# Kernel optimization log

Measured on AMD Instinct MI355X. Metric: run time of the kernel, lower is better.

## Reference

```python
"""One inference step of a 2-layer hybrid streaming encoder trunk (chunk-causal, CHUNK=64).

Layer 0: short gated convolution mixer (LFM2 style) + SwiGLU FFN.
Layer 1: chunked band attention with clipped relative-position bias (U2 style) + SwiGLU FFN.
Every sub-layer is sandwich-normalised: x = x + RMSNorm_post(f(RMSNorm_pre(x))).

Inputs:
  x_prompt  (BATCH, SEQ, D_MODEL)        first SEQ frames of BATCH new streams (positions 0..SEQ-1)
  x_sample  (DEC_BATCH, DEC_SEQ, D_MODEL) next DEC_SEQ frames of DEC_BATCH running streams (positions PAST_LEN..)
  state_conv (N_CONV_LAYERS, DEC_BATCH, CONV_WIDTH-1, D_MODEL)  last 2 conv-input rows per stream
  cache_k, cache_v (N_ATTN_LAYERS, DEC_BATCH, min(BAND_PAST, PAST_LEN), N_HEADS, HEAD_DIM)
      K/V rows of the newest frames the chunk band can still read
  followed by all weights.

Output tuple:
  y_prompt            (BATCH, SEQ, D_MODEL)
  y_sample            (DEC_BATCH, DEC_SEQ, D_MODEL)
  new_state_conv_p    (N_CONV_LAYERS, BATCH, CONV_WIDTH-1, D_MODEL)   last 2 conv-input rows of the prompt
  new_state_conv_s    (N_CONV_LAYERS, DEC_BATCH, CONV_WIDTH-1, D_MODEL) updated conv buffer of the sample group
  new_cache_k_p, new_cache_v_p (N_ATTN_LAYERS, BATCH, min(BAND_PAST, SEQ), N_HEADS, HEAD_DIM)
  new_cache_k_s, new_cache_v_s (N_ATTN_LAYERS, DEC_BATCH, DEC_SEQ, N_HEADS, HEAD_DIM)  new K/V rows
"""
import jax, jax.numpy as jnp
from jax import lax

D_MODEL = 1024
BATCH = 32
SEQ = 2048
DEPTH = 2
DEC_BATCH = 32
DEC_SEQ = 32
PAST_LEN = 1024

CHUNK = 64
N_MIXERS = 2
N_CONV_LAYERS = (DEPTH + 1) // 2
N_ATTN_LAYERS = DEPTH // 2
CONV_WIDTH = 3
N_HEADS = 16
HEAD_DIM = D_MODEL // N_HEADS
PAST_CHUNKS = 8
BAND_PAST = PAST_CHUNKS * CHUNK
BAND = BAND_PAST + CHUNK
MAX_REL_DIST = 128
D_FF = ((8 * D_MODEL + 3 * 256 - 1) // (3 * 256)) * 256
NORM_EPS = 1e-6
NEG_INF = -1e30


def rmsnorm(x, g):
    xf = x.astype(jnp.float32)
    inv = lax.rsqrt(jnp.mean(xf * xf, axis=-1, keepdims=True) + NORM_EPS)
    return (xf * inv * g.astype(jnp.float32)).astype(x.dtype)


def swiglu_ffn(h, w_gate_up, w_down):
    g, u = jnp.split(h @ w_gate_up, 2, axis=-1)
    return (jax.nn.silu(g) * u) @ w_down


def short_conv_mixer(h, conv_buf, w_in, conv_w, w_out):
    b_gate, c_gate, xh = jnp.split(h @ w_in, 3, axis=-1)
    u = c_gate * xh
    u_ext = jnp.concatenate([conv_buf, u], axis=1)
    T = u.shape[1]
    y = conv_w[0] * u_ext[:, 0:T]
    for tap in range(1, CONV_WIDTH):
        y = y + conv_w[tap] * u_ext[:, tap:tap + T]
    out = (b_gate * y) @ w_out
    return out, u_ext[:, -(CONV_WIDTH - 1):]


def _qkv(h, w_qkv):
    B, T, _ = h.shape
    q, k, v = jnp.split(h @ w_qkv, 3, axis=-1)
    shp = (B, T, N_HEADS, HEAD_DIM)
    return q.reshape(shp), k.reshape(shp), v.reshape(shp)


def _rel_bias(table, q_pos, k_pos):
    rel = jnp.clip(q_pos[:, None] - k_pos[None, :], -MAX_REL_DIST, MAX_REL_DIST) + MAX_REL_DIST
    return table[:, rel].astype(jnp.float32)


def _attend(q, k, v, bias, valid):
    s = jnp.einsum('bqhd,bkhd->bhqk', q, k).astype(jnp.float32) * (HEAD_DIM ** -0.5) + bias
    s = jnp.where(valid, s, NEG_INF)
    p = jax.nn.softmax(s, axis=-1)
    return jnp.einsum('bhqk,bkhd->bqhd', p.astype(v.dtype), v)


def chunk_attention_prompt(h, w_qkv, w_o, table):
    B, S, _ = h.shape
    nc = S // CHUNK
    q, k, v = _qkv(h, w_qkv)
    q_chunks = q.reshape(B, nc, CHUNK, N_HEADS, HEAD_DIM)
    pad = ((0, 0), (BAND_PAST, 0), (0, 0), (0, 0))
    k_pad = jnp.pad(k, pad)
    v_pad = jnp.pad(v, pad)
    band_pos = jnp.arange(BAND)
    bias = _rel_bias(table, jnp.arange(CHUNK) + BAND_PAST, band_pos)

    def one_chunk(c):
        q_c = lax.dynamic_index_in_dim(q_chunks, c, axis=1, keepdims=False)
        k_c = lax.dynamic_slice_in_dim(k_pad, c * CHUNK, BAND, axis=1)
        v_c = lax.dynamic_slice_in_dim(v_pad, c * CHUNK, BAND, axis=1)
        valid = (c * CHUNK - BAND_PAST + band_pos) >= 0
        return _attend(q_c, k_c, v_c, bias, valid)

    o = lax.map(one_chunk, jnp.arange(nc))
    o = jnp.moveaxis(o, 0, 1).reshape(B, S, D_MODEL)
    rows = min(BAND_PAST, S)
    return o @ w_o, k[:, S - rows:], v[:, S - rows:]


def chunk_attention_sample(h, cache_k, cache_v, w_qkv, w_o, table):
    B, T, _ = h.shape
    R = cache_k.shape[1]
    q, k, v = _qkv(h, w_qkv)
    k_all = jnp.concatenate([cache_k, k], axis=1)
    v_all = jnp.concatenate([cache_v, v], axis=1)
    bias = _rel_bias(table, R + jnp.arange(T), jnp.arange(R + T))
    o = _attend(q, k_all, v_all, bias, True).reshape(B, T, D_MODEL)
    return o @ w_o, k, v


def setup_inputs(seed: int = 0) -> dict:
    key = jax.random.key(seed)
    ks = jax.random.split(key, 20)
    f32 = jnp.float32

    def nrm(k, shape, scale):
        return jax.random.normal(k, shape, f32) * scale

    kv_rows = min(BAND_PAST, PAST_LEN)
    d_inv = D_MODEL ** -0.5
    return {
        'x_prompt': nrm(ks[0], (BATCH, SEQ, D_MODEL), 1.0),
        'x_sample': nrm(ks[1], (DEC_BATCH, DEC_SEQ, D_MODEL), 1.0),
        'state_conv': nrm(ks[2], (N_CONV_LAYERS, DEC_BATCH, CONV_WIDTH - 1, D_MODEL), 1.0),
        'cache_k': nrm(ks[3], (N_ATTN_LAYERS, DEC_BATCH, kv_rows, N_HEADS, HEAD_DIM), 1.0),
        'cache_v': nrm(ks[4], (N_ATTN_LAYERS, DEC_BATCH, kv_rows, N_HEADS, HEAD_DIM), 1.0),
        'conv_w_in': nrm(ks[5], (N_CONV_LAYERS, D_MODEL, 3 * D_MODEL), d_inv),
        'conv_kernel': nrm(ks[6], (N_CONV_LAYERS, CONV_WIDTH, D_MODEL), CONV_WIDTH ** -0.5),
        'conv_w_out': nrm(ks[7], (N_CONV_LAYERS, D_MODEL, D_MODEL), d_inv),
        'attn_w_qkv': nrm(ks[8], (N_ATTN_LAYERS, D_MODEL, 3 * D_MODEL), d_inv),
        'attn_w_o': nrm(ks[9], (N_ATTN_LAYERS, D_MODEL, D_MODEL), d_inv),
        'attn_rel_bias': nrm(ks[10], (N_ATTN_LAYERS, N_HEADS, 2 * MAX_REL_DIST + 1), 0.5),
        'norm_mix_pre': 1.0 + nrm(ks[11], (DEPTH, D_MODEL), 0.05),
        'norm_mix_post': 1.0 + nrm(ks[12], (DEPTH, D_MODEL), 0.05),
        'norm_ffn_pre': 1.0 + nrm(ks[13], (DEPTH, D_MODEL), 0.05),
        'norm_ffn_post': 1.0 + nrm(ks[14], (DEPTH, D_MODEL), 0.05),
        'ffn_w_gate_up': nrm(ks[15], (DEPTH, D_MODEL, 2 * D_FF), d_inv),
        'ffn_w_down': nrm(ks[16], (DEPTH, D_FF, D_MODEL), D_FF ** -0.5),
    }


def reference(x_prompt, x_sample, state_conv, cache_k, cache_v, conv_w_in, conv_kernel, conv_w_out,
              attn_w_qkv, attn_w_o, attn_rel_bias, norm_mix_pre, norm_mix_post, norm_ffn_pre,
              norm_ffn_post, ffn_w_gate_up, ffn_w_down):
    xp, xs = x_prompt, x_sample
    conv_p, conv_s, kp_l, vp_l, ks_l, vs_l = [], [], [], [], [], []
    for i in range(DEPTH):
        j = i // N_MIXERS
        hp = rmsnorm(xp, norm_mix_pre[i])
        hs = rmsnorm(xs, norm_mix_pre[i])
        if i % N_MIXERS == 0:
            zero_buf = jnp.zeros((xp.shape[0], CONV_WIDTH - 1, D_MODEL), xp.dtype)
            mp, bp = short_conv_mixer(hp, zero_buf, conv_w_in[j], conv_kernel[j], conv_w_out[j])
            ms, bs = short_conv_mixer(hs, state_conv[j], conv_w_in[j], conv_kernel[j], conv_w_out[j])
            conv_p.append(bp)
            conv_s.append(bs)
        else:
            mp, kp, vp = chunk_attention_prompt(hp, attn_w_qkv[j], attn_w_o[j], attn_rel_bias[j])
            ms, kn, vn = chunk_attention_sample(hs, cache_k[j], cache_v[j], attn_w_qkv[j], attn_w_o[j],
                                                attn_rel_bias[j])
            kp_l.append(kp)
            vp_l.append(vp)
            ks_l.append(kn)
            vs_l.append(vn)
        xp = xp + rmsnorm(mp, norm_mix_post[i])
        xs = xs + rmsnorm(ms, norm_mix_post[i])
        fp = swiglu_ffn(rmsnorm(xp, norm_ffn_pre[i]), ffn_w_gate_up[i], ffn_w_down[i])
        fs = swiglu_ffn(rmsnorm(xs, norm_ffn_pre[i]), ffn_w_gate_up[i], ffn_w_down[i])
        xp = xp + rmsnorm(fp, norm_ffn_post[i])
        xs = xs + rmsnorm(fs, norm_ffn_post[i])
    return (xp, xs, jnp.stack(conv_p), jnp.stack(conv_s), jnp.stack(kp_l), jnp.stack(vp_l),
            jnp.stack(ks_l), jnp.stack(vs_l))
```

## Files before the change

kernel.hip:

```cpp
#include <hip/hip_runtime.h>
#include <hip/hip_cooperative_groups.h>
#include <cstdio>
#include <cstdint>
namespace cg = cooperative_groups;
namespace pg8 {
#define PG8_LAS __attribute__((address_space(3)))
typedef unsigned short bf16_t;
typedef short bf16x8 __attribute__((ext_vector_type(8)));
typedef float f32x4 __attribute__((ext_vector_type(4)));
typedef unsigned u32x4 __attribute__((ext_vector_type(4)));
constexpr int BM = 256, BK = 64, HALF = 128, HTB = HALF * BK * 2  , STAGE_BYTES = 8 * HTB, NXCD = 8, WGM = 8;

__host__ __device__ __forceinline__ int lds_byte(int r, int c) { const int st = (r >> 4) * 2 + (c >> 5), rr = r & 15, cc = c & 31, ob = rr * 64 + cc * 2; return st * 1024 + (ob ^ (((ob >> 9) & 1) << 5)); }
__host__ __device__ __forceinline__ void stage_rc(int b, int& R, int& C) { const int st = b / 1024, sb = b % 1024, swz = sb ^ (((sb >> 9) & 1) << 5); R = (st >> 1) * 16 + swz / 64; C = (st & 1) * 32 + (swz % 64) / 2; }
__host__ __device__ __forceinline__ int perm32(int rho) { const int n = rho >> 4, i = rho & 15; return 8 * (i >> 2) + 4 * n + (i & 3); }

struct Unit { int pm, pn; };
struct Gemm { const bf16_t* A; const bf16_t* Bt; int M, N, K; };

struct StaticOrder {
    int nM, nN, nwg, G, c;
    __host__ __device__ void init(int M, int N, int G_, int c_) { nM = M / BM; nN = N / BM; nwg = nM * nN; G = G_; c = c_; }
    __host__ __device__ bool next(int i, Unit& u) const {
        const long L = (long)i * G + c; if (L >= nwg) return false;
// ... 31 lines not shown
            for (int n = 0; n < 2; ++n) bv[bj][n] = bias ? *(const f32x4*)(bias + bcol0 + bj * HALF + 4 * n) : (f32x4){0.f, 0.f, 0.f, 0.f};
#pragma unroll
        for (int ai = 0; ai < 2; ++ai)
#pragma unroll
            for (int m = 0; m < 4; ++m) { bf16_t* rowp = base + (size_t)(row0 + ai * HALF + m * 16) * ldc + col0;
#pragma unroll
                for (int bj = 0; bj < 2; ++bj) { f32x4 v0 = acc[ai][bj][m][0] + bv[bj][0], v1 = acc[ai][bj][m][1] + bv[bj][1];
                    if (ACT == 1) { f32x2 a = gelu_pk((f32x2){v0[0], v0[1]}), b = gelu_pk((f32x2){v0[2], v0[3]}), c = gelu_pk((f32x2){v1[0], v1[1]}), d = gelu_pk((f32x2){v1[2], v1[3]});
                        v0 = (f32x4){a.x, a.y, b.x, b.y}; v1 = (f32x4){c.x, c.y, d.x, d.y}; }
                    v0 = v0 * sc; v1 = v1 * sc; u32x4 w; w.x = cvt_pk_bf16(v0[0], v0[1]); w.y = cvt_pk_bf16(v0[2], v0[3]); w.z = cvt_pk_bf16(v1[0], v1[1]); w.w = cvt_pk_bf16(v1[2], v1[3]);
                    *(u32x4*)(rowp + bj * HALF) = w; } }
    }
};
template <class Epi, class Sched, bool ALIGN_EPI = false, bool SP2 = false>
__device__ __forceinline__ void gemm_phase(PG8_LAS unsigned char* lds, const Gemm g, const Sched& S, const Epi& E) {
    const int tid = threadIdx.x, wid = __builtin_amdgcn_readfirstlane(tid >> 6), lane = tid & 63, wr = wid >> 2, wc = wid & 3, fr = lane & 15, fq = lane >> 4;
    const int K = g.K, nt = K / BK;
    unsigned voffA[2], voffB[2];
#pragma unroll
    for (int i = 0; i < 2; ++i) { int R, C; stage_rc(tid * 16 + i * 8192, R, C); const int Rb = Epi::PERM ? ((R & ~31) + perm32(R & 31)) : R;
        voffA[i] = (unsigned)(R * K + C) * 2u; voffB[i] = (unsigned)(Rb * K + C) * 2u; }
    const size_t kstep = (size_t)(BK * 2);
    const size_t hstep = (size_t)HALF * K * 2;
    const size_t tstep = 2 * hstep;
    const unsigned ldsw = (unsigned)wid * 1024u;
    const int aoff = lds_byte(wr * 64 + fr, fq * 8), boff = lds_byte(wc * 32 + fr, fq * 8);
#define PG8_SA(b, h) (((b) * 2 + (h)) * HTB)
#define PG8_SB(b, h) ((4 + (b) * 2 + (h)) * HTB)
#define PG8_STAGE(bufoff, gbase, voff) do { _Pragma("unroll") for (int _i = 0; _i < 2; ++_i) \
        __builtin_amdgcn_global_load_lds((const unsigned*)((const char*)(gbase) + (voff)[_i]), (PG8_LAS unsigned*)(lds + (bufoff) + ldsw + _i * 8192), 16, 0, 0); } while (0)
#define PG8_LDA(dst, b, h) do { _Pragma("unroll") for (int m = 0; m < 4; ++m) _Pragma("unroll") for (int k = 0; k < 2; ++k) dst[m][k] = *(const PG8_LAS bf16x8*)(lds + PG8_SA(b, h) + aoff + m * 2048 + k * 1024); } while (0)
// ... 105 lines not shown
typedef unsigned u32x2 __attribute__((ext_vector_type(2)));
typedef float f32x4 __attribute__((ext_vector_type(4)));
typedef float f32x16 __attribute__((ext_vector_type(16)));
typedef short bf16x8 __attribute__((ext_vector_type(8)));
typedef short s16x4 __attribute__((ext_vector_type(4)));

constexpr int D = 1024, NB = 32, SEQ = 2048, DB = 32, DS = 32, NH = 16, HD = 64, DFF = 2816;
constexpr int MP = NB * SEQ;
constexpr int MS = DB * DS;
constexpr int M = MP + MS;
constexpr int CROWS = 512;
constexpr float EPS = 1e-6f;
constexpr float LOG2E = 1.4426950408889634f;
constexpr float QSCALE = 0.125f * LOG2E;
constexpr int NWAVES = 8;

constexpr size_t O_Y = 0;
constexpr size_t O_CONVP = (size_t)M * D;
constexpr size_t O_CONVS = O_CONVP + 65536;
constexpr size_t O_KP = O_CONVS + 65536;
constexpr size_t O_VP = O_KP + (size_t)NB * CROWS * D;
constexpr size_t O_KS = O_VP + (size_t)NB * CROWS * D;
constexpr size_t O_VS = O_KS + (size_t)MS * D;
constexpr size_t O_END = O_VS + (size_t)MS * D;

constexpr size_t MiB = 1u << 20;
constexpr size_t WS_WIN = 0, WS_WOUT = 6 * MiB, WS_WGU0 = 8 * MiB, WS_WGU1 = 19 * MiB, WS_WD0 = 30 * MiB, WS_WD1 = 30 * MiB + 5632 * 1024,
                 WS_WQKV = 41 * MiB, WS_WO = 47 * MiB, WS_KC = 50 * MiB, WS_VC = 82 * MiB, WS_CTL = 120 * MiB;
constexpr size_t WS_XN = 128 * MiB, WS_A = 258 * MiB, WS_B = 388 * MiB, WS_C = 518 * MiB, WS_MO = 648 * MiB, WS_O = 128 * MiB  , WS_XR = 778 * MiB, WS_END = 908 * MiB;

// ... 132 lines not shown
                const float inv2 = 1.0f / sqrtf(wave_sum(s2[k]) * (1.f / D) + EPS);
                u32x2* xo = (u32x2*)(XR + (size_t)mm[k] * D) + lane; u32x2* o8 = (u32x2*)(XN + (size_t)mm[k] * D) + lane;
#pragma unroll
                for (int j = 0; j < 4; ++j) { const f32x4 gg = g2[64 * j]; const f32x4 x = xv[k][j];
                    u32x2 wx; wx.x = pk2(x.x, x.y); wx.y = pk2(x.z, x.w); xo[64 * j] = wx;
                    u32x2 w; w.x = pk2(x.x * inv2 * gg.x, x.y * inv2 * gg.y); w.y = pk2(x.z * inv2 * gg.z, x.w * inv2 * gg.w); o8[64 * j] = w; }
            }
        }
    }
}

namespace att {
__device__ __forceinline__ int crow(int i, int h) { return (i & 3) + 8 * (i >> 2) + 4 * h; }
typedef short v4i16_t __attribute__((ext_vector_type(4)));
__device__ __forceinline__ s16x4 vtr(const LAS unsigned char* p) { return __builtin_bit_cast(s16x4, __builtin_amdgcn_ds_read_tr16_b64_v4i16((LAS v4i16_t*)p)); }
struct Item { const bf16_t* q; const bf16_t* kc; const bf16_t* vc; const bf16_t* kn; const bf16_t* vn; bf16_t* o; int nc, kt0, kt1, qpos0, head; };

__device__ __forceinline__ void load_tile(const Item& it, int kt, int lane, bf16x8 (&kf)[4], u32x4 (&vr)[4]) {
    const int r = lane & 31, h = lane >> 5;
    const bf16_t* kp = kt < it.nc ? it.kc + (size_t)kt * 32 * 1024 : it.kn + (size_t)(kt - it.nc) * 32 * 1024;
    const bf16_t* vp = kt < it.nc ? it.vc + (size_t)kt * 32 * 1024 : it.vn + (size_t)(kt - it.nc) * 32 * 1024;
#pragma unroll
    for (int s = 0; s < 4; ++s) kf[s] = *(const bf16x8*)(kp + (size_t)r * 1024 + 16 * s + 8 * h);
#pragma unroll
    for (int i = 0; i < 4; ++i) vr[i] = *(const u32x4*)(vp + (size_t)((lane >> 3) + 8 * i) * 1024 + (lane & 7) * 8);
}

__device__ __forceinline__ void attn_item(const Item& it, LAS unsigned char* vlds, LAS float* tab, const float* table, int lane) {
    const int r = lane & 31, h = lane >> 5;
    asm volatile("s_waitcnt lgkmcnt(0)" ::: "memory");
    for (int i = lane; i < 257; i += 64) tab[i] = table[it.head * 257 + i] * LOG2E;
// ... 51 lines not shown
        w0.x = pk2(p[0], p[1]); w0.y = pk2(p[2], p[3]); w0.z = pk2(p[4], p[5]); w0.w = pk2(p[6], p[7]);
        w1.x = pk2(p[8], p[9]); w1.y = pk2(p[10], p[11]); w1.z = pk2(p[12], p[13]); w1.w = pk2(p[14], p[15]);
        const bf16x8 pf0 = __builtin_bit_cast(bf16x8, w0), pf1 = __builtin_bit_cast(bf16x8, w1);
        asm volatile("s_waitcnt lgkmcnt(0)" ::: "memory");
#pragma unroll
        for (int s = 0; s < 2; ++s) {
            const s16x4 a_lo = vtr(trbase + (16 * s) * 128), a_hi = vtr(trbase + (16 * s + 8) * 128);
            const s16x4 b_lo = vtr(trbase + (16 * s) * 128 + 64), b_hi = vtr(trbase + (16 * s + 8) * 128 + 64);
            const bf16x8 va = __builtin_shufflevector(a_lo, a_hi, 0, 1, 2, 3, 4, 5, 6, 7), vb = __builtin_shufflevector(b_lo, b_hi, 0, 1, 2, 3, 4, 5, 6, 7);
            o0 = __builtin_amdgcn_mfma_f32_32x32x16_bf16(va, s == 0 ? pf0 : pf1, o0, 0, 0, 0);
            o1 = __builtin_amdgcn_mfma_f32_32x32x16_bf16(vb, s == 0 ? pf0 : pf1, o1, 0, 0, 0);
        }
#pragma unroll
        for (int s = 0; s < 4; ++s) { kf[s] = kn_[s]; vr[s] = vn_[s]; }
    }
    lrun += __shfl_xor(lrun, 32);
    const float inv = 1.0f / lrun;
    bf16_t* orow = it.o + (size_t)r * 1024 + 4 * h;
#pragma unroll
    for (int g4 = 0; g4 < 4; ++g4) {
        u32x2 a, b;
        a.x = pk2(o0[4 * g4] * inv, o0[4 * g4 + 1] * inv); a.y = pk2(o0[4 * g4 + 2] * inv, o0[4 * g4 + 3] * inv);
        b.x = pk2(o1[4 * g4] * inv, o1[4 * g4 + 1] * inv); b.y = pk2(o1[4 * g4 + 2] * inv, o1[4 * g4 + 3] * inv);
        *(u32x2*)(orow + 8 * g4) = a; *(u32x2*)(orow + 32 + 8 * g4) = b;
    }
}

constexpr int KROW = 144, KTILE = 64 * KROW, VTILE = 64 * 128, A_K = 0, A_V = 2 * KTILE, A_TAB = A_V + 2 * VTILE, A_SLOT = A_TAB + 1040;
__device__ __forceinline__ void attn_unit(int b, int hh, int cq, const bf16_t* Qg, const bf16_t* Kg, const bf16_t* Vg, bf16_t* Og, const float* table, LAS unsigned char* lds, int tid, int lane, int wave) {
    const int r = lane & 31, h = lane >> 5;
    const int c = 4 * cq + (wave >> 1), half = wave & 1;
    const int j0 = (4 * cq - 8) > 0 ? (4 * cq - 8) : 0, j1 = 4 * cq + 3;
    const size_t rb = (size_t)b * SEQ;
    LAS float* tab = (LAS float*)(lds + A_TAB);
    if (tid < 257) tab[tid] = table[hh * 257 + tid] * LOG2E;
    const int lrow = tid >> 3, lch = tid & 7;
    const bf16_t* kgp = Kg + (rb + lrow) * D + hh * HD + lch * 8; const bf16_t* vgp = Vg + (rb + lrow) * D + hh * HD + lch * 8;
    const int kwoff = A_K + lrow * KROW + lch * 16, vwoff = A_V + lrow * 128 + ((lch ^ (((lrow >> 1) & 1) << 2)) << 4);
    u32x4 kreg = *(const u32x4*)(kgp + (size_t)j0 * 64 * D), vreg = *(const u32x4*)(vgp + (size_t)j0 * 64 * D);
    bf16x8 qf[4];
    const bf16_t* qp = Qg + (rb + 64 * c + 32 * half + r) * D + hh * HD + 8 * h;
#pragma unroll
    for (int s = 0; s < 4; ++s) qf[s] = *(const bf16x8*)(qp + 16 * s);
    *(LAS u32x4*)(lds + kwoff) = kreg; *(LAS u32x4*)(lds + vwoff) = vreg;
    f32x16 o0, o1;
#pragma unroll
    for (int i = 0; i < 16; ++i) { o0[i] = 0.f; o1[i] = 0.f; }
    float mrun = 0.f, lrun = 0.f;
    const int i16 = lane & 15, q4 = i16 >> 2, p4 = i16 & 3, g = (lane >> 4) & 1;
    const int troff = A_V + (4 * h + q4) * 128 + ((32 * g) ^ (((q4 >> 1) & 1) << 6)) + 8 * p4;
    const int kroff = A_K + r * KROW + 16 * h;
    __syncthreads();
    const float cfar = tab[256];
    const int qpos = 64 * c + 32 * half + r;
    for (int j = j0; j <= j1; ++j) {
        const int bufk = ((j - j0) & 1) * KTILE, bufv = ((j - j0) & 1) * VTILE;
        if (j < j1) { kreg = *(const u32x4*)(kgp + (size_t)(j + 1) * 64 * D); vreg = *(const u32x4*)(vgp + (size_t)(j + 1) * 64 * D); }
        if (j >= c - 8 && j <= c) {
            f32x16 p0, p1;
            if (j <= c - 3) {
                const float ci = cfar - mrun;
#pragma unroll
                for (int i = 0; i < 16; ++i) { p0[i] = ci; p1[i] = ci; }
            } else {
                const int d0 = qpos - 64 * j - 4 * h + 128;
#pragma unroll
                for (int i = 0; i < 16; ++i) { int a0 = d0 - (i & 3) - 8 * (i >> 2), a1 = a0 - 32; a0 = a0 < 0 ? 0 : (a0 > 256 ? 256 : a0); a1 = a1 < 0 ? 0 : (a1 > 256 ? 256 : a1);
                    p0[i] = tab[a0] - mrun; p1[i] = tab[a1] - mrun; }
            }
#pragma unroll
            for (int s = 0; s < 4; ++s) {
                const bf16x8 ka = *(const LAS bf16x8*)(lds + bufk + kroff + 32 * s), kb = *(const LAS bf16x8*)(lds + bufk + kroff + 32 * KROW + 32 * s);
                p0 = __builtin_amdgcn_mfma_f32_32x32x16_bf16(ka, qf[s], p0, 0, 0, 0);
                p1 = __builtin_amdgcn_mfma_f32_32x32x16_bf16(kb, qf[s], p1, 0, 0, 0);
            }
            float tm = fmaxf(p0[0], p1[0]);
#pragma unroll
            for (int i = 1; i < 16; ++i) tm = fmaxf(tm, fmaxf(p0[i], p1[i]));
            { auto rr = __builtin_amdgcn_permlane32_swap(__float_as_uint(tm), __float_as_uint(tm), false, false); tm = fmaxf(__uint_as_float(rr[0]), __uint_as_float(rr[1])); }
            if (__any(tm > 0.f)) {
                const float dl = fmaxf(tm, 0.f); mrun += dl;
                const float sc = __builtin_amdgcn_exp2f(-dl); lrun *= sc;
#pragma unroll
                for (int i = 0; i < 16; ++i) { p0[i] -= dl; p1[i] -= dl; o0[i] *= sc; o1[i] *= sc; }
            }
            float ps = 0.f;
#pragma unroll
            for (int i = 0; i < 16; ++i) { p0[i] = __builtin_amdgcn_exp2f(p0[i]); p1[i] = __builtin_amdgcn_exp2f(p1[i]); ps += p0[i] + p1[i]; }
            lrun += ps;
            u32x4 w0, w1, w2, w3;
            w0.x = pk2(p0[0], p0[1]); w0.y = pk2(p0[2], p0[3]); w0.z = pk2(p0[4], p0[5]); w0.w = pk2(p0[6], p0[7]);
            w1.x = pk2(p0[8], p0[9]); w1.y = pk2(p0[10], p0[11]); w1.z = pk2(p0[12], p0[13]); w1.w = pk2(p0[14], p0[15]);
            w2.x = pk2(p1[0], p1[1]); w2.y = pk2(p1[2], p1[3]); w2.z = pk2(p1[4], p1[5]); w2.w = pk2(p1[6], p1[7]);
            w3.x = pk2(p1[8], p1[9]); w3.y = pk2(p1[10], p1[11]); w3.z = pk2(p1[12], p1[13]); w3.w = pk2(p1[14], p1[15]);
            const bf16x8 pf[4] = {__builtin_bit_cast(bf16x8, w0), __builtin_bit_cast(bf16x8, w1), __builtin_bit_cast(bf16x8, w2), __builtin_bit_cast(bf16x8, w3)};
#pragma unroll
            for (int ks = 0; ks < 4; ++ks) {
                const LAS unsigned char* tb = lds + bufv + troff + ks * 16 * 128;
                const s16x4 a_lo = vtr(tb), a_hi = vtr(tb + 8 * 128);
                const LAS unsigned char* tb1 = lds + bufv + (troff ^ 64) + ks * 16 * 128;
                const s16x4 b_lo = vtr(tb1), b_hi = vtr(tb1 + 8 * 128);
                const bf16x8 va = __builtin_shufflevector(a_lo, a_hi, 0, 1, 2, 3, 4, 5, 6, 7), vb = __builtin_shufflevector(b_lo, b_hi, 0, 1, 2, 3, 4, 5, 6, 7);
                o0 = __builtin_amdgcn_mfma_f32_32x32x16_bf16(va, pf[ks], o0, 0, 0, 0);
                o1 = __builtin_amdgcn_mfma_f32_32x32x16_bf16(vb, pf[ks], o1, 0, 0, 0);
            }
        }
        if (j < j1) { const int nbk = ((j + 1 - j0) & 1) * KTILE, nbv = ((j + 1 - j0) & 1) * VTILE; *(LAS u32x4*)(lds + nbk + kwoff) = kreg; *(LAS u32x4*)(lds + nbv + vwoff) = vreg; }
        __syncthreads();
    }
    lrun += __shfl_xor(lrun, 32);
    const float inv = 1.0f / lrun;
    bf16_t* orow = Og + (rb + 64 * c + 32 * half + r) * D + hh * HD + 4 * h;
#pragma unroll
    for (int g4 = 0; g4 < 4; ++g4) {
        u32x2 x, y;
        x.x = pk2(o0[4 * g4] * inv, o0[4 * g4 + 1] * inv); x.y = pk2(o0[4 * g4 + 2] * inv, o0[4 * g4 + 3] * inv);
        y.x = pk2(o1[4 * g4] * inv, o1[4 * g4 + 1] * inv); y.y = pk2(o1[4 * g4 + 2] * inv, o1[4 * g4 + 3] * inv);
        *(u32x2*)(orow + 8 * g4) = x; *(u32x2*)(orow + 32 + 8 * g4) = y;
    }
}
}


__global__ void __launch_bounds__(NWAVES * 64, 2) fwd_kernel(Args a) {
    extern __shared__ __attribute__((aligned(16))) unsigned char lds_raw[];
    cg::grid_group grid = cg::this_grid();
    LAS unsigned char* lds = (LAS unsigned char*)lds_raw;
    const int tid = threadIdx.x, lane = tid & 63, wave = __builtin_amdgcn_readfirstlane(tid >> 6);
    const int G = gridDim.x, gw = blockIdx.x * NWAVES + wave, NGW = G * NWAVES;
    unsigned char* ws = a.ws;
    bf16_t* Win_t = (bf16_t*)(ws + WS_WIN); bf16_t* Wout_t = (bf16_t*)(ws + WS_WOUT);
    bf16_t* Wgu_t0 = (bf16_t*)(ws + WS_WGU0); bf16_t* Wgu_t1 = (bf16_t*)(ws + WS_WGU1);
    bf16_t* Wd_t0 = (bf16_t*)(ws + WS_WD0); bf16_t* Wd_t1 = (bf16_t*)(ws + WS_WD1);
    bf16_t* Wqkv_t = (bf16_t*)(ws + WS_WQKV); bf16_t* Wo_t = (bf16_t*)(ws + WS_WO);
// ... 22 lines not shown
        {
            const size_t n8 = (size_t)DB * CROWS * D / 8; const size_t gt = (size_t)blockIdx.x * (NWAVES * 64) + tid, NT = (size_t)G * NWAVES * 64;
            for (size_t i = gt; i < 2 * n8; i += NT) {
                const float* src = i < n8 ? a.cache_k + i * 8 : a.cache_v + (i - n8) * 8; bf16_t* dst = i < n8 ? KC + i * 8 : VC + (i - n8) * 8;
                const f32x4 v0 = *(const f32x4*)src, v1 = *(const f32x4*)(src + 4);
                u32x4 w; w.x = pk2(v0.x, v0.y); w.y = pk2(v0.z, v0.w); w.z = pk2(v1.x, v1.y); w.w = pk2(v1.z, v1.w);
                *(u32x4*)dst = w;
            }
        }
        for (int m = gw; m < M; m += NGW) { const float* xr = m < MP ? a.x_prompt + (size_t)m * D : a.x_sample + (size_t)(m - MP) * D; norm_row(xr, a.norm_mix_pre, XN + (size_t)m * D, lane); }
    }
    grid.sync();
    { pg8::Gemm g{XN, Win_t, M, 3 * D, D}; pg8::StaticOrder S; S.init(M, 3 * D, G, (int)blockIdx.x); pg8::EpiConvIn E{BA, BB};
      pg8::gemm_phase<pg8::EpiConvIn, pg8::StaticOrder, true, true>(lds, g, S, E); }
    grid.sync();
    for (int m = gw; m < M; m += NGW) {
        const bool samp = m >= MP; const int t = samp ? ((m - MP) & 31) : (m & 2047); const int b = samp ? ((m - MP) >> 5) : (m >> 11); const int T = samp ? DS : SEQ;
        const u32x2* u0p = (const u32x2*)(BB + (size_t)m * D) + lane; const u32x2* bgp = (const u32x2*)(BA + (size_t)m * D) + lane;
        const f32x4* w0 = (const f32x4*)a.conv_kernel + lane; const f32x4* w1 = w0 + 256; const f32x4* w2 = w0 + 512;
        const float* st = a.state_conv + (size_t)b * 2 * D;
        u32x2* yo = (u32x2*)(BC + (size_t)m * D) + lane;
        float* so = nullptr;
        if (t >= T - 2) so = a.out + (samp ? O_CONVS : O_CONVP) + ((size_t)b * 2 + (t - (T - 2))) * D;
#pragma unroll
        for (int j = 0; j < 4; ++j) {
            const u32x2 uw = u0p[64 * j]; const f32x4 u0 = (f32x4){bflo(uw.x), bfhi(uw.x), bflo(uw.y), bfhi(uw.y)};
            f32x4 u1 = (f32x4){0.f, 0.f, 0.f, 0.f}, u2 = u1;
            if (t >= 1) { const u32x2 w = u0p[64 * j - 256]; u1 = (f32x4){bflo(w.x), bfhi(w.x), bflo(w.y), bfhi(w.y)}; }
            else if (samp) u1 = *((const f32x4*)(st + D) + lane + 64 * j);
            if (t >= 2) { const u32x2 w = u0p[64 * j - 512]; u2 = (f32x4){bflo(w.x), bfhi(w.x), bflo(w.y), bfhi(w.y)}; }
            else if (samp) u2 = *((const f32x4*)(st + (t == 1 ? D : 0)) + lane + 64 * j);
            const u32x2 bw = bgp[64 * j]; const f32x4 bg = (f32x4){bflo(bw.x), bfhi(bw.x), bflo(bw.y), bfhi(bw.y)};
            const f32x4 y = bg * (w0[64 * j] * u2 + w1[64 * j] * u1 + w2[64 * j] * u0);
            u32x2 o; o.x = pk2(y.x, y.y); o.y = pk2(y.z, y.w); yo[64 * j] = o;
            if (so) *((f32x4*)so + lane + 64 * j) = u0;
        }
    }
    grid.sync();
    { pg8::Gemm g{BC, Wout_t, M, D, D}; pg8::StaticOrder S; S.init(M, D, G, (int)blockIdx.x); pg8::EpiBf16<0> E{MO, D, nullptr, 0, 0, 1.f};
      pg8::gemm_phase<pg8::EpiBf16<0>, pg8::StaticOrder, true, true>(lds, g, S, E); }
    grid.sync();
    res_pass<0, 0>(a, MO, XR, XN, Y, a.norm_mix_post, a.norm_ffn_pre, gw, NGW, lane);
    grid.sync();
    { pg8::Gemm g{XN, Wgu_t0, M, 2 * DFF, D}; pg8::StaticOrder S; S.init(M, 2 * DFF, G, (int)blockIdx.x); pg8::EpiSwiGLU E{HB};
      pg8::gemm_phase<pg8::EpiSwiGLU, pg8::StaticOrder, true, true>(lds, g, S, E); }
    grid.sync();
    { pg8::Gemm g{HB, Wd_t0, M, D, DFF}; pg8::StaticOrder S; S.init(M, D, G, (int)blockIdx.x); pg8::EpiBf16<0> E{MO, D, nullptr, 0, 0, 1.f};
      pg8::gemm_phase<pg8::EpiBf16<0>, pg8::StaticOrder, true, true>(lds, g, S, E); }
    grid.sync();
    res_pass<1, 0>(a, MO, XR, XN, Y, a.norm_ffn_post, a.norm_mix_pre + D, gw, NGW, lane);
    grid.sync();
    { pg8::Gemm g{XN, Wqkv_t, M, 3 * D, D}; pg8::StaticOrder S; S.init(M, 3 * D, G, (int)blockIdx.x);
      pg8::EpiBf16<0> E{BA, D, nullptr, D, (size_t)(WS_B - WS_A) / 2, QSCALE};
      pg8::gemm_phase<pg8::EpiBf16<0>, pg8::StaticOrder, true, true>(lds, g, S, E); }
    grid.sync();
    {
        for (int i = gw; i < 2 * (NB * CROWS + MS); i += NGW) {
            const int kv = i >= (NB * CROWS + MS); const int j = kv ? i - (NB * CROWS + MS) : i;
            size_t srow; float* dst;
            if (j < NB * CROWS) { srow = (size_t)(j >> 9) * SEQ + (SEQ - CROWS) + (j & 511); dst = a.out + (kv ? O_VP : O_KP) + (size_t)j * D; }
            else { srow = (size_t)MP + (j - NB * CROWS); dst = a.out + (kv ? O_VS : O_KS) + (size_t)(j - NB * CROWS) * D; }
            const u32x2* sp = (const u32x2*)((kv ? BC : BB) + srow * D) + lane;
#pragma unroll
            for (int jj = 0; jj < 4; ++jj) { const u32x2 w = sp[64 * jj]; *((f32x4*)dst + lane + 64 * jj) = (f32x4){bflo(w.x), bfhi(w.x), bflo(w.y), bfhi(w.y)}; }
        }
        constexpr int NGS = (DB * NH) / 8, NPU = NB * NH * 8;
        LAS unsigned char* vlds = lds + wave * 4096; LAS float* tabw = (LAS float*)(lds + 32768 + wave * 1088);
        volatile LAS int* slot = (volatile LAS int*)(lds + 65536);
        for (;;) {
            if (tid == 0) *slot = (int)atomicAdd(qctr, 1u);
            __syncthreads();
            const int wi = *slot;
            __syncthreads();
            if (wi >= NGS + NPU) break;
            if (wi < NGS) {
                att::Item it;
                const int si = wi * 8 + wave, b = si >> 4, hh = si & 15;
                const size_t rb = (size_t)MP + (size_t)b * DS;
                it.q = BA + rb * D + hh * HD; it.o = OB + rb * D + hh * HD;
                it.kc = KC + (size_t)b * CROWS * D + hh * HD; it.vc = VC + (size_t)b * CROWS * D + hh * HD; it.kn = BB + rb * D + hh * HD; it.vn = BC + rb * D + hh * HD; it.nc = CROWS / 32;
                it.kt0 = 0; it.kt1 = CROWS / 32 + 1; it.qpos0 = CROWS; it.head = hh;
                att::attn_item(it, vlds, tabw, a.attn_rel_bias, lane);
                __syncthreads();
            } else {
                const int u = wi - NGS, bh = u >> 3, cq = 7 - (u & 7);
                att::attn_unit(bh >> 4, bh & 15, cq, BA, BB, BC, OB, a.attn_rel_bias, lds, tid, lane, wave);
            }
        }
    }
    grid.sync();
    { pg8::Gemm g{OB, Wo_t, M, D, D}; pg8::StaticOrder S; S.init(M, D, G, (int)blockIdx.x); pg8::EpiBf16<0> E{MO, D, nullptr, 0, 0, 1.f};
      pg8::gemm_phase<pg8::EpiBf16<0>, pg8::StaticOrder, true, true>(lds, g, S, E); }
    grid.sync();
    res_pass<1, 0>(a, MO, XR, XN, Y, a.norm_mix_post + D, a.norm_ffn_pre + D, gw, NGW, lane);
    grid.sync();
    { pg8::Gemm g{XN, Wgu_t1, M, 2 * DFF, D}; pg8::StaticOrder S; S.init(M, 2 * DFF, G, (int)blockIdx.x); pg8::EpiSwiGLU E{HB};
      pg8::gemm_phase<pg8::EpiSwiGLU, pg8::StaticOrder, true, true>(lds, g, S, E); }
    grid.sync();
    { pg8::Gemm g{HB, Wd_t1, M, D, DFF}; pg8::StaticOrder S; S.init(M, D, G, (int)blockIdx.x); pg8::EpiBf16<0> E{MO, D, nullptr, 0, 0, 1.f};
      pg8::gemm_phase<pg8::EpiBf16<0>, pg8::StaticOrder, true, true>(lds, g, S, E); }
    grid.sync();
    res_pass<1, 1>(a, MO, XR, XN, Y, a.norm_ffn_post + D, nullptr, gw, NGW, lane);
// ... 23 lines not shown
```

Measured before the change: 4.626 ms.

## Fuse K/V cache output into attention, pipeline attention loads, block conv rows

Drops the separate pass that converted K/V cache rows to fp32 outputs and writes them from inside the prompt and sample attention routines while the tiles are already loaded. The prompt attention loop gains deeper prefetch (two tiles ahead), seeds far-band scores through the MFMA accumulator, uses v_max3 reductions, a lazy max-rescale threshold, and a raw barrier. The work-queue atomic is prefetched one item ahead. The short conv now processes four rows per wave with register-held weights. REP_* macros add replication knobs for profiling. The lazy rescale threshold risks fp precision drift.

Measured after the change: 4.402 ms. 4.9% less time.

```diff
diff --git a/kernel.hip b/kernel.hip
--- a/kernel.hip
+++ b/kernel.hip
@@ -69,7 +69,7 @@
 };
 template <class Epi, class Sched, bool ALIGN_EPI = false, bool SP2 = false>
 __device__ __forceinline__ void gemm_phase(PG8_LAS unsigned char* lds, const Gemm g, const Sched& S, const Epi& E) {
-    const int tid = threadIdx.x, wid = __builtin_amdgcn_readfirstlane(tid >> 6), lane = tid & 63, wr = wid >> 2, wc = wid & 3, fr = lane & 15, fq = lane >> 4;
+    int tid_ = threadIdx.x; asm volatile("" : "+v"(tid_)); const int tid = tid_, wid = __builtin_amdgcn_readfirstlane(tid >> 6), lane = tid & 63, wr = wid >> 2, wc = wid & 3, fr = lane & 15, fq = lane >> 4;
     const int K = g.K, nt = K / BK;
     unsigned voffA[2], voffB[2];
 #pragma unroll
@@ -205,6 +205,15 @@
 constexpr float LOG2E = 1.4426950408889634f;
 constexpr float QSCALE = 0.125f * LOG2E;
 constexpr int NWAVES = 8;
+#ifndef REP_KVOUT
+#define REP_KVOUT 1
+#endif
+#ifndef REP_SAMPLE
+#define REP_SAMPLE 1
+#endif
+#ifndef REP_PROMPT
+#define REP_PROMPT 1
+#endif
 
 constexpr size_t O_Y = 0;
 constexpr size_t O_CONVP = (size_t)M * D;
@@ -367,7 +376,7 @@
 __device__ __forceinline__ int crow(int i, int h) { return (i & 3) + 8 * (i >> 2) + 4 * h; }
 typedef short v4i16_t __attribute__((ext_vector_type(4)));
 __device__ __forceinline__ s16x4 vtr(const LAS unsigned char* p) { return __builtin_bit_cast(s16x4, __builtin_amdgcn_ds_read_tr16_b64_v4i16((LAS v4i16_t*)p)); }
-struct Item { const bf16_t* q; const bf16_t* kc; const bf16_t* vc; const bf16_t* kn; const bf16_t* vn; bf16_t* o; int nc, kt0, kt1, qpos0, head; };
+struct Item { const bf16_t* q; const bf16_t* kc; const bf16_t* vc; const bf16_t* kn; const bf16_t* vn; bf16_t* o; float* kso; float* vso; int nc, kt0, kt1, qpos0, head; };
 
 __device__ __forceinline__ void load_tile(const Item& it, int kt, int lane, bf16x8 (&kf)[4], u32x4 (&vr)[4]) {
     const int r = lane & 31, h = lane >> 5;
@@ -449,6 +458,15 @@
 #pragma unroll
         for (int s = 0; s < 4; ++s) { kf[s] = kn_[s]; vr[s] = vn_[s]; }
     }
+    if (it.kso) {
+        load_tile(it, it.nc, lane, kf, vr);
+#pragma unroll
+        for (int s = 0; s < 4; ++s) { const u32x4 w = __builtin_bit_cast(u32x4, kf[s]); float* d = it.kso + (size_t)r * 1024 + 16 * s + 8 * h;
+            *(f32x4*)d = (f32x4){bflo(w.x), bfhi(w.x), bflo(w.y), bfhi(w.y)}; *(f32x4*)(d + 4) = (f32x4){bflo(w.z), bfhi(w.z), bflo(w.w), bfhi(w.w)}; }
+#pragma unroll
+        for (int i = 0; i < 4; ++i) { const u32x4 w = vr[i]; float* d = it.vso + (size_t)((lane >> 3) + 8 * i) * 1024 + (lane & 7) * 8;
+            *(f32x4*)d = (f32x4){bflo(w.x), bfhi(w.x), bflo(w.y), bfhi(w.y)}; *(f32x4*)(d + 4) = (f32x4){bflo(w.z), bfhi(w.z), bflo(w.w), bfhi(w.w)}; }
+    }
     lrun += __shfl_xor(lrun, 32);
     const float inv = 1.0f / lrun;
     bf16_t* orow = it.o + (size_t)r * 1024 + 4 * h;
@@ -461,23 +479,31 @@
     }
 }
 
-constexpr int KROW = 144, KTILE = 64 * KROW, VTILE = 64 * 128, A_K = 0, A_V = 2 * KTILE, A_TAB = A_V + 2 * VTILE, A_SLOT = A_TAB + 1040;
-__device__ __forceinline__ void attn_unit(int b, int hh, int cq, const bf16_t* Qg, const bf16_t* Kg, const bf16_t* Vg, bf16_t* Og, const float* table, LAS unsigned char* lds, int tid, int lane, int wave) {
+constexpr int KROW = 144, KTILE = 64 * KROW, VTILE = 64 * 128, A_K = 0, A_V = 2 * KTILE, A_TAB = A_V + 2 * VTILE, A_SLOT = A_TAB + 1296;
+__device__ __forceinline__ float max3f(float a, float b, float c) { float r; asm("v_max3_f32 %0, %1, %2, %3" : "=v"(r) : "v"(a), "v"(b), "v"(c)); return r; }
+__device__ __forceinline__ void attn_unit(int b, int hh, int cq, const bf16_t* Qg, const bf16_t* Kg, const bf16_t* Vg, bf16_t* Og, float* kout, float* vout, const float* table, LAS unsigned char* lds, int tid, int lane, int wave) {
+    constexpr float THR = 8.0f;
     const int r = lane & 31, h = lane >> 5;
     const int c = 4 * cq + (wave >> 1), half = wave & 1;
     const int j0 = (4 * cq - 8) > 0 ? (4 * cq - 8) : 0, j1 = 4 * cq + 3;
     const size_t rb = (size_t)b * SEQ;
     LAS float* tab = (LAS float*)(lds + A_TAB);
-    if (tid < 257) tab[tid] = table[hh * 257 + tid] * LOG2E;
+    if (tid < 324) tab[tid] = table[hh * 257 + (tid < 256 ? tid : 256)] * LOG2E;
     const int lrow = tid >> 3, lch = tid & 7;
     const bf16_t* kgp = Kg + (rb + lrow) * D + hh * HD + lch * 8; const bf16_t* vgp = Vg + (rb + lrow) * D + hh * HD + lch * 8;
     const int kwoff = A_K + lrow * KROW + lch * 16, vwoff = A_V + lrow * 128 + ((lch ^ (((lrow >> 1) & 1) << 2)) << 4);
+    const long korow = (long)b * CROWS - (SEQ - CROWS) + lrow; float* kop = kout + korow * D + hh * HD + lch * 8; float* vop = vout + korow * D + hh * HD + lch * 8;
+#define ATT_KVOUT(tile) do { if (cq >= 6 && (tile) >= 4 * cq) { float* kd = kop + (long)(tile) * 64 * D; float* vd = vop + (long)(tile) * 64 * D; \
+        *(f32x4*)kd = (f32x4){bflo(kreg.x), bfhi(kreg.x), bflo(kreg.y), bfhi(kreg.y)}; *(f32x4*)(kd + 4) = (f32x4){bflo(kreg.z), bfhi(kreg.z), bflo(kreg.w), bfhi(kreg.w)}; \
+        *(f32x4*)vd = (f32x4){bflo(vreg.x), bfhi(vreg.x), bflo(vreg.y), bfhi(vreg.y)}; *(f32x4*)(vd + 4) = (f32x4){bflo(vreg.z), bfhi(vreg.z), bflo(vreg.w), bfhi(vreg.w)}; } } while (0)
     u32x4 kreg = *(const u32x4*)(kgp + (size_t)j0 * 64 * D), vreg = *(const u32x4*)(vgp + (size_t)j0 * 64 * D);
     bf16x8 qf[4];
     const bf16_t* qp = Qg + (rb + 64 * c + 32 * half + r) * D + hh * HD + 8 * h;
 #pragma unroll
     for (int s = 0; s < 4; ++s) qf[s] = *(const bf16x8*)(qp + 16 * s);
     *(LAS u32x4*)(lds + kwoff) = kreg; *(LAS u32x4*)(lds + vwoff) = vreg;
+    ATT_KVOUT(j0);
+    kreg = *(const u32x4*)(kgp + (size_t)(j0 + 1) * 64 * D); vreg = *(const u32x4*)(vgp + (size_t)(j0 + 1) * 64 * D);
     f32x16 o0, o1;
 #pragma unroll
     for (int i = 0; i < 16; ++i) { o0[i] = 0.f; o1[i] = 0.f; }
@@ -487,42 +513,54 @@
     const int kroff = A_K + r * KROW + 16 * h;
     __syncthreads();
     const float cfar = tab[256];
+    f32x16 negf;
+#pragma unroll
+    for (int i = 0; i < 16; ++i) negf[i] = cfar;
+    asm volatile("" : "+v"(negf));
     const int qpos = 64 * c + 32 * half + r;
+    bool first = true;
     for (int j = j0; j <= j1; ++j) {
         const int bufk = ((j - j0) & 1) * KTILE, bufv = ((j - j0) & 1) * VTILE;
-        if (j < j1) { kreg = *(const u32x4*)(kgp + (size_t)(j + 1) * 64 * D); vreg = *(const u32x4*)(vgp + (size_t)(j + 1) * 64 * D); }
+        if (j < j1) { const int nbk = ((j + 1 - j0) & 1) * KTILE, nbv = ((j + 1 - j0) & 1) * VTILE; *(LAS u32x4*)(lds + nbk + kwoff) = kreg; *(LAS u32x4*)(lds + nbv + vwoff) = vreg; ATT_KVOUT(j + 1); }
+        if (j + 2 <= j1) { kreg = *(const u32x4*)(kgp + (size_t)(j + 2) * 64 * D); vreg = *(const u32x4*)(vgp + (size_t)(j + 2) * 64 * D); }
         if (j >= c - 8 && j <= c) {
             f32x16 p0, p1;
+            bf16x8 ka[4], kb[4];
+#pragma unroll
+            for (int s = 0; s < 4; ++s) { ka[s] = *(const LAS bf16x8*)(lds + bufk + kroff + 32 * s); kb[s] = *(const LAS bf16x8*)(lds + bufk + kroff + 32 * KROW + 32 * s); }
             if (j <= c - 3) {
-                const float ci = cfar - mrun;
-#pragma unroll
-                for (int i = 0; i < 16; ++i) { p0[i] = ci; p1[i] = ci; }
+                p0 = __builtin_amdgcn_mfma_f32_32x32x16_bf16(ka[0], qf[0], negf, 0, 0, 0);
+                p1 = __builtin_amdgcn_mfma_f32_32x32x16_bf16(kb[0], qf[0], negf, 0, 0, 0);
             } else {
-                const int d0 = qpos - 64 * j - 4 * h + 128;
-#pragma unroll
-                for (int i = 0; i < 16; ++i) { int a0 = d0 - (i & 3) - 8 * (i >> 2), a1 = a0 - 32; a0 = a0 < 0 ? 0 : (a0 > 256 ? 256 : a0); a1 = a1 < 0 ? 0 : (a1 > 256 ? 256 : a1);
-                    p0[i] = tab[a0] - mrun; p1[i] = tab[a1] - mrun; }
-            }
-#pragma unroll
-            for (int s = 0; s < 4; ++s) {
-                const bf16x8 ka = *(const LAS bf16x8*)(lds + bufk + kroff + 32 * s), kb = *(const LAS bf16x8*)(lds + bufk + kroff + 32 * KROW + 32 * s);
-                p0 = __builtin_amdgcn_mfma_f32_32x32x16_bf16(ka, qf[s], p0, 0, 0, 0);
-                p1 = __builtin_amdgcn_mfma_f32_32x32x16_bf16(kb, qf[s], p1, 0, 0, 0);
-            }
-            float tm = fmaxf(p0[0], p1[0]);
-#pragma unroll
-            for (int i = 1; i < 16; ++i) tm = fmaxf(tm, fmaxf(p0[i], p1[i]));
+                const LAS float* tb = tab + (qpos - 64 * j - 4 * h + 128 - 59);
+#pragma unroll
+                for (int i = 0; i < 16; ++i) { p0[i] = tb[59 - ((i & 3) + 8 * (i >> 2))] - mrun; p1[i] = tb[59 - 32 - ((i & 3) + 8 * (i >> 2))] - mrun; }
+                p0 = __builtin_amdgcn_mfma_f32_32x32x16_bf16(ka[0], qf[0], p0, 0, 0, 0);
+                p1 = __builtin_amdgcn_mfma_f32_32x32x16_bf16(kb[0], qf[0], p1, 0, 0, 0);
+            }
+#pragma unroll
+            for (int s = 1; s < 4; ++s) {
+                p0 = __builtin_amdgcn_mfma_f32_32x32x16_bf16(ka[s], qf[s], p0, 0, 0, 0);
+                p1 = __builtin_amdgcn_mfma_f32_32x32x16_bf16(kb[s], qf[s], p1, 0, 0, 0);
+            }
+            float ta = max3f(p0[0], p0[1], p1[0]), tb2 = max3f(p0[2], p0[3], p1[1]);
+            ta = max3f(ta, p1[2], p1[3]);
+#pragma unroll
+            for (int i = 4; i < 16; i += 4) { ta = max3f(ta, p0[i], p0[i + 1]); tb2 = max3f(tb2, p0[i + 2], p0[i + 3]); ta = max3f(ta, p1[i], p1[i + 1]); tb2 = max3f(tb2, p1[i + 2], p1[i + 3]); }
+            float tm = fmaxf(ta, tb2);
             { auto rr = __builtin_amdgcn_permlane32_swap(__float_as_uint(tm), __float_as_uint(tm), false, false); tm = fmaxf(__uint_as_float(rr[0]), __uint_as_float(rr[1])); }
-            if (__any(tm > 0.f)) {
-                const float dl = fmaxf(tm, 0.f); mrun += dl;
+            if (first || __any(tm > THR)) {
+                const float dl = first ? tm : fmaxf(tm, 0.f); mrun += dl;
                 const float sc = __builtin_amdgcn_exp2f(-dl); lrun *= sc;
 #pragma unroll
-                for (int i = 0; i < 16; ++i) { p0[i] -= dl; p1[i] -= dl; o0[i] *= sc; o1[i] *= sc; }
-            }
-            float ps = 0.f;
-#pragma unroll
-            for (int i = 0; i < 16; ++i) { p0[i] = __builtin_amdgcn_exp2f(p0[i]); p1[i] = __builtin_amdgcn_exp2f(p1[i]); ps += p0[i] + p1[i]; }
-            lrun += ps;
+                for (int i = 0; i < 16; ++i) { p0[i] -= dl; p1[i] -= dl; o0[i] *= sc; o1[i] *= sc; negf[i] = cfar - mrun; }
+                asm volatile("" : "+v"(negf));
+                first = false;
+            }
+            float ps0 = 0.f, ps1 = 0.f;
+#pragma unroll
+            for (int i = 0; i < 16; ++i) { p0[i] = __builtin_amdgcn_exp2f(p0[i]); p1[i] = __builtin_amdgcn_exp2f(p1[i]); ps0 += p0[i]; ps1 += p1[i]; }
+            lrun += ps0 + ps1;
             u32x4 w0, w1, w2, w3;
             w0.x = pk2(p0[0], p0[1]); w0.y = pk2(p0[2], p0[3]); w0.z = pk2(p0[4], p0[5]); w0.w = pk2(p0[6], p0[7]);
             w1.x = pk2(p0[8], p0[9]); w1.y = pk2(p0[10], p0[11]); w1.z = pk2(p0[12], p0[13]); w1.w = pk2(p0[14], p0[15]);
@@ -540,8 +578,7 @@
                 o1 = __builtin_amdgcn_mfma_f32_32x32x16_bf16(vb, pf[ks], o1, 0, 0, 0);
             }
         }
-        if (j < j1) { const int nbk = ((j + 1 - j0) & 1) * KTILE, nbv = ((j + 1 - j0) & 1) * VTILE; *(LAS u32x4*)(lds + nbk + kwoff) = kreg; *(LAS u32x4*)(lds + nbv + vwoff) = vreg; }
-        __syncthreads();
+        asm volatile("s_waitcnt lgkmcnt(0)\n\ts_barrier" ::: "memory");
     }
     lrun += __shfl_xor(lrun, 32);
     const float inv = 1.0f / lrun;
@@ -553,6 +590,7 @@
         y.x = pk2(o1[4 * g4] * inv, o1[4 * g4 + 1] * inv); y.y = pk2(o1[4 * g4 + 2] * inv, o1[4 * g4 + 3] * inv);
         *(u32x2*)(orow + 8 * g4) = x; *(u32x2*)(orow + 32 + 8 * g4) = y;
     }
+#undef ATT_KVOUT
 }
 }
 
@@ -605,26 +643,47 @@
     { pg8::Gemm g{XN, Win_t, M, 3 * D, D}; pg8::StaticOrder S; S.init(M, 3 * D, G, (int)blockIdx.x); pg8::EpiConvIn E{BA, BB};
       pg8::gemm_phase<pg8::EpiConvIn, pg8::StaticOrder, true, true>(lds, g, S, E); }
     grid.sync();
-    for (int m = gw; m < M; m += NGW) {
-        const bool samp = m >= MP; const int t = samp ? ((m - MP) & 31) : (m & 2047); const int b = samp ? ((m - MP) >> 5) : (m >> 11); const int T = samp ? DS : SEQ;
-        const u32x2* u0p = (const u32x2*)(BB + (size_t)m * D) + lane; const u32x2* bgp = (const u32x2*)(BA + (size_t)m * D) + lane;
-        const f32x4* w0 = (const f32x4*)a.conv_kernel + lane; const f32x4* w1 = w0 + 256; const f32x4* w2 = w0 + 512;
-        const float* st = a.state_conv + (size_t)b * 2 * D;
-        u32x2* yo = (u32x2*)(BC + (size_t)m * D) + lane;
-        float* so = nullptr;
-        if (t >= T - 2) so = a.out + (samp ? O_CONVS : O_CONVP) + ((size_t)b * 2 + (t - (T - 2))) * D;
-#pragma unroll
-        for (int j = 0; j < 4; ++j) {
-            const u32x2 uw = u0p[64 * j]; const f32x4 u0 = (f32x4){bflo(uw.x), bfhi(uw.x), bflo(uw.y), bfhi(uw.y)};
-            f32x4 u1 = (f32x4){0.f, 0.f, 0.f, 0.f}, u2 = u1;
-            if (t >= 1) { const u32x2 w = u0p[64 * j - 256]; u1 = (f32x4){bflo(w.x), bfhi(w.x), bflo(w.y), bfhi(w.y)}; }
-            else if (samp) u1 = *((const f32x4*)(st + D) + lane + 64 * j);
-            if (t >= 2) { const u32x2 w = u0p[64 * j - 512]; u2 = (f32x4){bflo(w.x), bfhi(w.x), bflo(w.y), bfhi(w.y)}; }
-            else if (samp) u2 = *((const f32x4*)(st + (t == 1 ? D : 0)) + lane + 64 * j);
-            const u32x2 bw = bgp[64 * j]; const f32x4 bg = (f32x4){bflo(bw.x), bfhi(bw.x), bflo(bw.y), bfhi(bw.y)};
-            const f32x4 y = bg * (w0[64 * j] * u2 + w1[64 * j] * u1 + w2[64 * j] * u0);
-            u32x2 o; o.x = pk2(y.x, y.y); o.y = pk2(y.z, y.w); yo[64 * j] = o;
-            if (so) *((f32x4*)so + lane + 64 * j) = u0;
+    {
+        const f32x4* wp = (const f32x4*)a.conv_kernel + lane;
+        f32x4 w0[4], w1[4], w2[4];
+#pragma unroll
+        for (int j = 0; j < 4; ++j) { w0[j] = wp[64 * j]; w1[j] = wp[256 + 64 * j]; w2[j] = wp[512 + 64 * j]; }
+        for (int blk = gw; blk < M / 4; blk += NGW) {
+            const int m0 = blk * 4; const bool samp = m0 >= MP; const int t0 = samp ? ((m0 - MP) & 31) : (m0 & 2047); const int b = samp ? ((m0 - MP) >> 5) : (m0 >> 11); const int T = samp ? DS : SEQ;
+            const u32x2* up = (const u32x2*)(BB + (size_t)m0 * D) + lane; const u32x2* bp = (const u32x2*)(BA + (size_t)m0 * D) + lane;
+            u32x2 ur[6][4], br[4][4];
+#pragma unroll
+            for (int k = 2; k < 6; ++k)
+#pragma unroll
+                for (int j = 0; j < 4; ++j) { ur[k][j] = up[(k - 2) * 256 + 64 * j]; br[k - 2][j] = bp[(k - 2) * 256 + 64 * j]; }
+            f32x4 h0[4], h1[4];
+            if (t0 > 0) {
+#pragma unroll
+                for (int j = 0; j < 4; ++j) { const u32x2 a0 = up[64 * j - 512], a1 = up[64 * j - 256];
+                    h0[j] = (f32x4){bflo(a0.x), bfhi(a0.x), bflo(a0.y), bfhi(a0.y)}; h1[j] = (f32x4){bflo(a1.x), bfhi(a1.x), bflo(a1.y), bfhi(a1.y)}; }
+            } else if (samp) {
+                const f32x4* st = (const f32x4*)(a.state_conv + (size_t)b * 2 * D) + lane;
+#pragma unroll
+                for (int j = 0; j < 4; ++j) { h0[j] = st[64 * j]; h1[j] = st[256 + 64 * j]; }
+            } else {
+#pragma unroll
+                for (int j = 0; j < 4; ++j) { h0[j] = (f32x4){0.f, 0.f, 0.f, 0.f}; h1[j] = h0[j]; }
+            }
+            u32x2* yo = (u32x2*)(BC + (size_t)m0 * D) + lane;
+            float* so = (t0 == T - 4) ? a.out + (samp ? O_CONVS : O_CONVP) + (size_t)b * 2 * D : nullptr;
+#pragma unroll
+            for (int j = 0; j < 4; ++j) {
+                f32x4 u2 = h0[j], u1 = h1[j];
+#pragma unroll
+                for (int k = 0; k < 4; ++k) {
+                    const u32x2 uw = ur[k + 2][j]; const f32x4 u0 = (f32x4){bflo(uw.x), bfhi(uw.x), bflo(uw.y), bfhi(uw.y)};
+                    const u32x2 bw = br[k][j]; const f32x4 bg = (f32x4){bflo(bw.x), bfhi(bw.x), bflo(bw.y), bfhi(bw.y)};
+                    const f32x4 y = bg * (w0[j] * u2 + w1[j] * u1 + w2[j] * u0);
+                    u32x2 o; o.x = pk2(y.x, y.y); o.y = pk2(y.z, y.w); yo[k * 256 + 64 * j] = o;
+                    if (so && k >= 2) *((f32x4*)(so + (size_t)(k - 2) * D) + lane + 64 * j) = u0;
+                    u2 = u1; u1 = u0;
+                }
+            }
         }
     }
     grid.sync();
@@ -646,37 +705,33 @@
       pg8::gemm_phase<pg8::EpiBf16<0>, pg8::StaticOrder, true, true>(lds, g, S, E); }
     grid.sync();
     {
-        for (int i = gw; i < 2 * (NB * CROWS + MS); i += NGW) {
-            const int kv = i >= (NB * CROWS + MS); const int j = kv ? i - (NB * CROWS + MS) : i;
-            size_t srow; float* dst;
-            if (j < NB * CROWS) { srow = (size_t)(j >> 9) * SEQ + (SEQ - CROWS) + (j & 511); dst = a.out + (kv ? O_VP : O_KP) + (size_t)j * D; }
-            else { srow = (size_t)MP + (j - NB * CROWS); dst = a.out + (kv ? O_VS : O_KS) + (size_t)(j - NB * CROWS) * D; }
-            const u32x2* sp = (const u32x2*)((kv ? BC : BB) + srow * D) + lane;
-#pragma unroll
-            for (int jj = 0; jj < 4; ++jj) { const u32x2 w = sp[64 * jj]; *((f32x4*)dst + lane + 64 * jj) = (f32x4){bflo(w.x), bfhi(w.x), bflo(w.y), bfhi(w.y)}; }
-        }
-        constexpr int NGS = (DB * NH) / 8, NPU = NB * NH * 8;
+        constexpr int NGS1 = (DB * NH) / 8, NPU1 = NB * NH * 8, NGS = NGS1 * REP_SAMPLE, NPU = NPU1 * REP_PROMPT;
         LAS unsigned char* vlds = lds + wave * 4096; LAS float* tabw = (LAS float*)(lds + 32768 + wave * 1088);
         volatile LAS int* slot = (volatile LAS int*)(lds + 65536);
-        for (;;) {
-            if (tid == 0) *slot = (int)atomicAdd(qctr, 1u);
-            __syncthreads();
-            const int wi = *slot;
-            __syncthreads();
-            if (wi >= NGS + NPU) break;
+        if (tid == 0) *slot = (int)atomicAdd(qctr, 1u);
+        __syncthreads();
+        int wi = *slot;
+        __syncthreads();
+        while (wi < NGS + NPU) {
+            int nxt = 0;
+            if (tid == 0) nxt = (int)atomicAdd(qctr, 1u);
             if (wi < NGS) {
                 att::Item it;
-                const int si = wi * 8 + wave, b = si >> 4, hh = si & 15;
+                const int si = (wi % NGS1) * 8 + wave, b = si >> 4, hh = si & 15;
                 const size_t rb = (size_t)MP + (size_t)b * DS;
                 it.q = BA + rb * D + hh * HD; it.o = OB + rb * D + hh * HD;
                 it.kc = KC + (size_t)b * CROWS * D + hh * HD; it.vc = VC + (size_t)b * CROWS * D + hh * HD; it.kn = BB + rb * D + hh * HD; it.vn = BC + rb * D + hh * HD; it.nc = CROWS / 32;
                 it.kt0 = 0; it.kt1 = CROWS / 32 + 1; it.qpos0 = CROWS; it.head = hh;
+                it.kso = (wi < NGS1) ? a.out + O_KS + (size_t)b * DS * D + hh * HD : nullptr; it.vso = a.out + O_VS + (size_t)b * DS * D + hh * HD;
                 att::attn_item(it, vlds, tabw, a.attn_rel_bias, lane);
-                __syncthreads();
             } else {
-                const int u = wi - NGS, bh = u >> 3, cq = 7 - (u & 7);
-                att::attn_unit(bh >> 4, bh & 15, cq, BA, BB, BC, OB, a.attn_rel_bias, lds, tid, lane, wave);
-            }
+                const int u = (wi - NGS) % NPU1, bh = u >> 3, cq = 7 - (u & 7);
+                att::attn_unit(bh >> 4, bh & 15, cq, BA, BB, BC, OB, a.out + O_KP, a.out + O_VP, a.attn_rel_bias, lds, tid, lane, wave);
+            }
+            __syncthreads();
+            if (tid == 0) *slot = nxt;
+            __syncthreads();
+            wi = *slot;
         }
     }
     grid.sync();
```
